# Performance work log

Measured on AMD Instinct MI355X. Metric: run time of the kernel, lower is better.

Reference implementation:

```python
import jax
import jax.numpy as jnp
from jax import lax

D_MODEL = 1024
BATCH = 8
SEQ = 2048
DEPTH = 1

GRID_W = 64
CTX_LEN = 256
POOL_GROUPS = 4
POOL_WINDOWS = (2, 4, 8, 16)
POOL_WIDTH = D_MODEL // 2
POOL_GROUP_DIM = POOL_WIDTH // POOL_GROUPS
RET_HEADS = 8
RET_QK_DIM = D_MODEL // 16
RET_V_DIM = D_MODEL // 8
RET_QK_WIDTH = RET_HEADS * RET_QK_DIM
RET_V_WIDTH = RET_HEADS * RET_V_DIM
RET_CHUNK = 128
K_SCALE = RET_QK_DIM ** -0.5
ROPE_BASE = 10000.0
D_FF = ((8 * D_MODEL + 3 * 256 - 1) // (3 * 256)) * 256
EPS = 1e-6

P_OFF = 0
Q_OFF = P_OFF + POOL_WIDTH
K_OFF = Q_OFF + RET_QK_WIDTH
V_OFF = K_OFF + RET_QK_WIDTH
G_OFF = V_OFF + RET_V_WIDTH
GA_OFF = G_OFF + RET_V_WIDTH
GB_OFF = GA_OFF + D_MODEL
IN_WIDTH = GB_OFF + D_MODEL


def rms_norm(x, gain):
    xf = x.astype(jnp.float32)
    y = xf * lax.rsqrt(jnp.mean(xf * xf, axis=-1, keepdims=True) + EPS)
    return (y * gain.astype(jnp.float32)).astype(x.dtype)


def modulate(h, shift, scale):
    return h * (1.0 + scale) + shift


def swiglu(h, w1, w3, w2):
    return (jax.nn.silu(h @ w1) * (h @ w3)) @ w2


def centred_box_mean(u, window, axis):
    n = u.shape[axis]
    cs = jnp.cumsum(u.astype(jnp.float32), axis=axis)
    pad = [(0, 0)] * u.ndim
    pad[axis] = (1, 0)
    cs = jnp.pad(cs, pad)
    pos = jnp.arange(n)
    lo = jnp.clip(pos - window // 2, 0, n)
    hi = jnp.clip(pos + (window - window // 2), 0, n)
    total = jnp.take(cs, hi, axis=axis) - jnp.take(cs, lo, axis=axis)
    shape = [1] * u.ndim
    shape[axis] = n
    count = (hi - lo).astype(jnp.float32).reshape(shape)
    return (total / count).astype(u.dtype)


def pool_mixer(u, rows, w_pool, pool_scale):
    B, L, _ = u.shape
    groups = jnp.split(u, POOL_GROUPS, axis=-1)
    diffs = []
    for g, w in enumerate(POOL_WINDOWS):
        ug = groups[g]
        if rows is None:
            m = centred_box_mean(ug, w, 1)
        else:
            grid = ug.reshape(B, rows, GRID_W, POOL_GROUP_DIM)
            m = centred_box_mean(centred_box_mean(grid, w, 2), w, 1).reshape(B, L, POOL_GROUP_DIM)
        diffs.append(m - ug)
    d = jnp.stack(diffs, axis=2)
    y = jnp.einsum('blgc,gcd->blgd', d, w_pool)
    return y.reshape(B, L, POOL_WIDTH) * pool_scale


def rope_2d(length, dtype):
    t = jnp.arange(length)
    row = (t // GRID_W).astype(jnp.float32)
    col = (t % GRID_W).astype(jnp.float32)
    n_freq = RET_QK_DIM // 4
    inv_freq = ROPE_BASE ** (-jnp.arange(n_freq, dtype=jnp.float32) / n_freq)
    ang = jnp.concatenate([row[:, None] * inv_freq, col[:, None] * inv_freq], axis=-1)
    return jnp.cos(ang).astype(dtype), jnp.sin(ang).astype(dtype)


def apply_rope(t, cos, sin):
    half = t.shape[-1] // 2
    t1, t2 = t[..., :half], t[..., half:]
    cos = cos[None, :, None, :]
    sin = sin[None, :, None, :]
    return jnp.concatenate([t1 * cos - t2 * sin, t1 * sin + t2 * cos], axis=-1)


def chunk_retention(q, k, v, log_gamma, s0, include_diag):
    B, L, H, _ = q.shape
    Dv = v.shape[-1]
    C = RET_CHUNK
    n = L // C
    lg = log_gamma.astype(jnp.float32)
    idx = jnp.arange(C, dtype=jnp.float32)
    diff = idx[:, None] - idx[None, :]
    keep = (diff >= 0) if include_diag else (diff > 0)
    intra = jnp.where(keep[None], jnp.exp(lg[:, None, None] * jnp.maximum(diff, 0.0)[None]), 0.0).astype(q.dtype)
    q_dec = jnp.exp(lg[:, None] * (idx + 1.0)).astype(q.dtype)
    k_dec = jnp.exp(lg[:, None] * (C - 1.0 - idx)).astype(q.dtype)
    c_dec = jnp.exp(lg * C).astype(q.dtype)

    def to_chunks(t):
        return t.reshape(B, n, C, H, t.shape[-1]).transpose(1, 0, 3, 2, 4)

    def step(state, chunk):
        qi, ki, vi = chunk
        scores = jnp.einsum('bhqd,bhkd->bhqk', qi, ki) * intra[None]
        out = (jnp.einsum('bhqk,bhkv->bhqv', scores, vi)
               + jnp.einsum('bhqd,bhdv->bhqv', qi * q_dec[None, :, :, None], state))
        state = (state * c_dec[None, :, None, None]
                 + jnp.einsum('bhkd,bhkv->bhdv', ki * k_dec[None, :, :, None], vi))
        return state, out

    _, out = lax.scan(step, s0, (to_chunks(q), to_chunks(k), to_chunks(v)))
    return out.transpose(1, 0, 3, 2, 4).reshape(B, L, H, Dv)


def bidir_retention(q, k, v, lg_f, lg_b, s_f, s_b):
    y_f = chunk_retention(q, k, v, lg_f, s_f, True)
    y_b = chunk_retention(jnp.flip(q, 1), jnp.flip(k, 1), jnp.flip(v, 1), lg_b, s_b, False)
    return y_f + jnp.flip(y_b, 1)


def context_final_states(k, v, lg_f, lg_b):
    Lc = k.shape[1]
    pos = jnp.arange(Lc, dtype=jnp.float32)
    w_f = jnp.exp(lg_f.astype(jnp.float32)[:, None] * (Lc - 1.0 - pos)).astype(k.dtype)
    w_b = jnp.exp(lg_b.astype(jnp.float32)[:, None] * pos).astype(k.dtype)
    s_f = jnp.einsum('hl,blhd,blhv->bhdv', w_f, k, v)
    s_b = jnp.einsum('hl,blhd,blhv->bhdv', w_b, k, v)
    return s_f, s_b


def head_group_norm(y, gain):
    B, L, H, Dv = y.shape
    yf = y.astype(jnp.float32)
    mu = jnp.mean(yf, axis=-1, keepdims=True)
    var = jnp.mean(jnp.square(yf - mu), axis=-1, keepdims=True)
    yn = ((yf - mu) * lax.rsqrt(var + EPS)).reshape(B, L, H * Dv)
    return (yn * gain.astype(jnp.float32)).astype(y.dtype)


def token_mixers(z, rows, rope, s_f, s_b, lg_f, lg_b, w_pool, pool_scale, gn_w, w_pa, w_rb, w_o):
    B, L, _ = z.shape
    u = z[..., P_OFF:Q_OFF]
    q = z[..., Q_OFF:K_OFF].reshape(B, L, RET_HEADS, RET_QK_DIM)
    k = z[..., K_OFF:V_OFF].reshape(B, L, RET_HEADS, RET_QK_DIM) * K_SCALE
    v = z[..., V_OFF:G_OFF].reshape(B, L, RET_HEADS, RET_V_DIM)
    g = z[..., G_OFF:GA_OFF]
    gate_a = jax.nn.sigmoid(z[..., GA_OFF:GB_OFF])
    gate_b = jax.nn.sigmoid(z[..., GB_OFF:IN_WIDTH])
    branch_a = pool_mixer(u, rows, w_pool, pool_scale) @ w_pa
    if rope is not None:
        q = apply_rope(q, rope[0], rope[1])
        k = apply_rope(k, rope[0], rope[1])
    y = bidir_retention(q, k, v, lg_f, lg_b, s_f, s_b)
    y = head_group_norm(y, gn_w) * jax.nn.silu(g)
    branch_b = y @ w_rb
    return (gate_a * branch_a + gate_b * branch_b) @ w_o


def setup_inputs(seed: int = 0) -> dict:
    key = jax.random.key(seed)
    ks = jax.random.split(key, 21)

    def nrm(k, shape, scale):
        return jax.random.normal(k, shape, jnp.float32) * scale

    decay_logit = jnp.log(2.0 ** (5.0 + jnp.arange(RET_HEADS, dtype=jnp.float32)) - 1.0)
    return {
        'x': nrm(ks[0], (BATCH, SEQ, D_MODEL), 1.0),
        'c': nrm(ks[1], (BATCH, D_MODEL), 1.0),
        'ctx': nrm(ks[2], (BATCH, CTX_LEN, D_MODEL), 1.0),
        'c_ctx': nrm(ks[3], (D_MODEL,), 1.0),
        'w_ada': nrm(ks[4], (DEPTH, D_MODEL, 6 * D_MODEL), 0.5 * D_MODEL ** -0.5),
        'b_ada': nrm(ks[5], (DEPTH, 6 * D_MODEL), 0.01),
        'norm_mix': 1.0 + nrm(ks[6], (DEPTH, D_MODEL), 0.05),
        'norm_ffn': 1.0 + nrm(ks[7], (DEPTH, D_MODEL), 0.05),
        'w_in': nrm(ks[8], (DEPTH, D_MODEL, IN_WIDTH), D_MODEL ** -0.5),
        'w_pool': nrm(ks[9], (DEPTH, POOL_GROUPS, POOL_GROUP_DIM, POOL_GROUP_DIM), POOL_GROUP_DIM ** -0.5),
        'pool_scale': 1.0 + nrm(ks[10], (DEPTH, POOL_WIDTH), 0.1),
        'ret_decay_f': decay_logit + nrm(ks[11], (DEPTH, RET_HEADS), 0.1),
        'ret_decay_b': decay_logit + nrm(ks[12], (DEPTH, RET_HEADS), 0.1),
        'ret_gn_w': 1.0 + nrm(ks[13], (DEPTH, RET_V_WIDTH), 0.05),
        'w_pa': nrm(ks[14], (DEPTH, POOL_WIDTH, D_MODEL), POOL_WIDTH ** -0.5),
        'w_rb': nrm(ks[15], (DEPTH, RET_V_WIDTH, D_MODEL), RET_V_WIDTH ** -0.5),
        'w_o': nrm(ks[16], (DEPTH, D_MODEL, D_MODEL), D_MODEL ** -0.5),
        'w_ff1': nrm(ks[17], (DEPTH, D_MODEL, D_FF), D_MODEL ** -0.5),
        'w_ff3': nrm(ks[18], (DEPTH, D_MODEL, D_FF), D_MODEL ** -0.5),
        'w_ff2': nrm(ks[19], (DEPTH, D_FF, D_MODEL), D_FF ** -0.5),
        'norm_final': 1.0 + nrm(ks[20], (D_MODEL,), 0.05),
    }


def reference(x, c, ctx, c_ctx, w_ada, b_ada, norm_mix, norm_ffn, w_in, w_pool, pool_scale,
              ret_decay_f, ret_decay_b, ret_gn_w, w_pa, w_rb, w_o, w_ff1, w_ff3, w_ff2, norm_final):
    B, L, _ = x.shape
    rows = L // GRID_W
    rope = rope_2d(L, x.dtype)
    silu_c = jax.nn.silu(c)
    silu_cc = jax.nn.silu(c_ctx)
    for l in range(DEPTH):
        update_ctx = l < DEPTH - 1
        mod = silu_c @ w_ada[l] + b_ada[l]
        sh_m, sc_m, g_m, sh_f, sc_f, g_f = [m[:, None, :] for m in jnp.split(mod, 6, axis=-1)]
        mod_c = silu_cc @ w_ada[l] + b_ada[l]
        shc_m, scc_m, gc_m, shc_f, scc_f, gc_f = jnp.split(mod_c, 6, axis=-1)
        lg_f = jax.nn.log_sigmoid(ret_decay_f[l])
        lg_b = jax.nn.log_sigmoid(ret_decay_b[l])
        mixer_params = (lg_f, lg_b, w_pool[l], pool_scale[l], ret_gn_w[l], w_pa[l], w_rb[l], w_o[l])

        hc = modulate(rms_norm(ctx, norm_mix[l]), shc_m, scc_m)
        if update_ctx:
            zc = hc @ w_in[l]
            kc_raw, vc_raw = zc[..., K_OFF:V_OFF], zc[..., V_OFF:G_OFF]
        else:
            kvc = hc @ w_in[l][:, K_OFF:G_OFF]
            kc_raw, vc_raw = kvc[..., :RET_QK_WIDTH], kvc[..., RET_QK_WIDTH:]
        Lc = ctx.shape[1]
        kc = kc_raw.reshape(B, Lc, RET_HEADS, RET_QK_DIM) * K_SCALE
        vc = vc_raw.reshape(B, Lc, RET_HEADS, RET_V_DIM)
        s_f, s_b = context_final_states(kc, vc, lg_f, lg_b)

        h = modulate(rms_norm(x, norm_mix[l]), sh_m, sc_m)
        x = x + g_m * token_mixers(h @ w_in[l], rows, rope, s_f, s_b, *mixer_params)
        h = modulate(rms_norm(x, norm_ffn[l]), sh_f, sc_f)
        x = x + g_f * swiglu(h, w_ff1[l], w_ff3[l], w_ff2[l])

        if update_ctx:
            zero_state = jnp.zeros((B, RET_HEADS, RET_QK_DIM, RET_V_DIM), ctx.dtype)
            ctx = ctx + gc_m * token_mixers(zc, None, None, zero_state, zero_state, *mixer_params)
            hc = modulate(rms_norm(ctx, norm_ffn[l]), shc_f, scc_f)
            ctx = ctx + gc_f * swiglu(hc, w_ff1[l], w_ff3[l], w_ff2[l])
    return rms_norm(x, norm_final)
```

## Files before the change

### kernel.hip

```cpp
#include <hip/hip_runtime.h>
#include <hip/hip_cooperative_groups.h>
#include <cstdio>
#include <cstdint>
namespace cg = cooperative_groups;

#ifndef MK_PER_PHASE
#define MK_PER_PHASE 0
#endif

namespace pg8 {
#define PG8_LAS __attribute__((address_space(3)))
typedef unsigned short bf16_t;
typedef short bf16x8 __attribute__((ext_vector_type(8)));
typedef float f32x4 __attribute__((ext_vector_type(4)));
typedef unsigned u32x4 __attribute__((ext_vector_type(4)));
constexpr int BM = 256, BK = 64, HALF = 128, HTB = HALF * BK * 2  , STAGE_BYTES = 8 * HTB, NXCD = 8, WGM = 8;

__host__ __device__ __forceinline__ int lds_byte(int r, int c) { const int st = (r >> 4) * 2 + (c >> 5), rr = r & 15, cc = c & 31, ob = rr * 64 + cc * 2; return st * 1024 + (ob ^ (((ob >> 9) & 1) << 5)); }
__host__ __device__ __forceinline__ void stage_rc(int b, int& R, int& C) { const int st = b / 1024, sb = b % 1024, swz = sb ^ (((sb >> 9) & 1) << 5); R = (st >> 1) * 16 + swz / 64; C = (st & 1) * 32 + (swz % 64) / 2; }
__host__ __device__ __forceinline__ int perm32(int rho) { const int n = rho >> 4, i = rho & 15; return 8 * (i >> 2) + 4 * n + (i & 3); }

struct Unit { int pm, pn, g; };
struct Gemm { const bf16_t* A; const bf16_t* Bt; const bf16_t* A2; const bf16_t* Bt2; int K;
    __device__ __forceinline__ const char* abase(const Unit& u) const { return (const char*)(u.g ? A2 : A) + (size_t)u.pm * (size_t)(2 * HALF) * K * 2; }
// ... 203 lines not shown
                    *(u32x4*)(rowp + bj * 128) = w; } }
    }
};
template <bool ADD> struct EpiGate {
    static constexpr bool PERM = true, AFTER_DRAIN = false;
    const bf16* Z; int goff; bf16* O;
    __device__ __forceinline__ void operator()(const f32x4 (&acc)[2][2][4][2], const Unit& u, int wr, int wc, int fr, int fq) const {
        const int row0 = u.pm * 256 + wr * 64 + fr, col0 = u.pn * 256 + wc * 32 + 8 * fq;
#pragma unroll
        for (int ai = 0; ai < 2; ++ai) {
            u32x4 gt[4][2], ov[4][2];
#pragma unroll
            for (int m = 0; m < 4; ++m)
#pragma unroll
                for (int bj = 0; bj < 2; ++bj) { const size_t row = (size_t)(row0 + ai * 128 + m * 16); const int col = col0 + bj * 128;
                    gt[m][bj] = *(const u32x4*)(Z + row * INW + goff + col); if (ADD) ov[m][bj] = *(const u32x4*)(O + row * DM + col); }
#pragma unroll
            for (int m = 0; m < 4; ++m)
#pragma unroll
                for (int bj = 0; bj < 2; ++bj) { const size_t row = (size_t)(row0 + ai * 128 + m * 16); const int col = col0 + bj * 128;
                    float g[8], o[8]; unpack8(gt[m][bj], g); if (ADD) unpack8(ov[m][bj], o);
#pragma unroll
                    for (int e = 0; e < 8; ++e) { const float a = acc[ai][bj][m][e >> 2][e & 3]; o[e] = ADD ? (o[e] + g[e] * a) : (g[e] * a); }
                    *(u32x4*)(O + row * DM + col) = pack8(o); }
        }
    }
};
struct EpiRes {
    static constexpr bool PERM = true, AFTER_DRAIN = false;
    const float* base; float* out; const float* mod; int goff;
    __device__ __forceinline__ void operator()(const f32x4 (&acc)[2][2][4][2], const Unit& u, int wr, int wc, int fr, int fq) const {
        const int row0 = u.pm * 256 + wr * 64 + fr, col0 = u.pn * 256 + wc * 32 + 8 * fq, b = u.pm >> 3;
        const float* gp = mod + (size_t)b * MODW + goff + col0;
        f32x4 gv[2][2];
#pragma unroll
        for (int bj = 0; bj < 2; ++bj)
#pragma unroll
            for (int n = 0; n < 2; ++n) gv[bj][n] = *(const f32x4*)(gp + bj * 128 + 4 * n);
#pragma unroll
        for (int ai = 0; ai < 2; ++ai) {
            f32x4 bv[4][2][2];
#pragma unroll
            for (int m = 0; m < 4; ++m)
#pragma unroll
                for (int bj = 0; bj < 2; ++bj)
#pragma unroll
                    for (int n = 0; n < 2; ++n) bv[m][bj][n] = *(const f32x4*)(base + (size_t)(row0 + ai * 128 + m * 16) * DM + col0 + bj * 128 + 4 * n);
#pragma unroll
            for (int m = 0; m < 4; ++m)
#pragma unroll
                for (int bj = 0; bj < 2; ++bj)
#pragma unroll
                    for (int n = 0; n < 2; ++n) *(f32x4*)(out + (size_t)(row0 + ai * 128 + m * 16) * DM + col0 + bj * 128 + 4 * n) = bv[m][bj][n] + gv[bj][n] * acc[ai][bj][m][n];
        }
    }
};
struct EpiSwiglu {
    static constexpr bool PERM = true, AFTER_DRAIN = false;
    bf16* O;
    __device__ __forceinline__ void operator()(const f32x4 (&acc)[2][2][4][2], const Unit& u, int wr, int wc, int fr, int fq) const {
        const int row0 = u.pm * 256 + wr * 64 + fr, col0 = u.pn * 128 + wc * 32 + 8 * fq;
#pragma unroll
        for (int ai = 0; ai < 2; ++ai)
#pragma unroll
            for (int m = 0; m < 4; ++m) { float o[8];
#pragma unroll
                for (int e = 0; e < 8; ++e) o[e] = silu_(acc[ai][0][m][e >> 2][e & 3]) * acc[ai][1][m][e >> 2][e & 3];
                *(u32x4*)(O + (size_t)(row0 + ai * 128 + m * 16) * DFF + col0) = pack8(o); }
    }
};

__device__ __forceinline__ void transpose_item(const float* __restrict__ W, int K, int N, bf16* WT, int mode, LAS float* scr, int item, int lane) {
    const int nblk = N / 32, kb = item / nblk, nb = item % nblk, k0 = 64 * kb, n0 = 32 * nb;
    float tv[32];
#pragma unroll
    for (int i = 0; i < 32; ++i) tv[i] = W[(size_t)(k0 + 2 * i + (lane >> 5)) * N + n0 + (lane & 31)];
#pragma unroll
    for (int i = 0; i < 32; ++i) scr[(2 * i + (lane >> 5)) * 33 + (lane & 31)] = tv[i];
    LDS_WAIT(); asm volatile("" ::: "memory");
    const int c = lane & 7;
    const int drow0 = (mode == 0) ? n0 : (256 * (n0 >> 7) + (n0 & 127) + (mode == 2 ? 128 : 0));
#pragma unroll
    for (int j = 0; j < 4; ++j) { const int n = (lane >> 3) + 8 * j; const LAS float* s = scr + (8 * c) * 33 + n;
        u32x4 o; o.x = pk2(s[0 * 33], s[1 * 33]); o.y = pk2(s[2 * 33], s[3 * 33]); o.z = pk2(s[4 * 33], s[5 * 33]); o.w = pk2(s[6 * 33], s[7 * 33]);
        *(u32x4*)(WT + (size_t)(drow0 + n) * K + k0 + 8 * c) = o; }
    LDS_WAIT(); asm volatile("" ::: "memory");
}
__device__ __forceinline__ void wcomb_item(const float* __restrict__ w_pool, const float* __restrict__ pscale, const float* __restrict__ w_pa, bf16* WcT, int item, int lane) {
    const int g = item >> 7, rem = item & 127, n = (rem >> 3) * 64 + lane, c0 = (rem & 7) * 16;
    float wcol[128];
#pragma unroll
    for (int d = 0; d < 128; ++d) wcol[d] = w_pa[(size_t)(g * 128 + d) * DM + n];
#pragma unroll
    for (int d = 0; d < 128; ++d) wcol[d] *= pscale[g * 128 + d];
    float res[16];
#pragma unroll 2
    for (int cc = 0; cc < 16; ++cc) { const float* wr = w_pool + (size_t)(g * 128 + c0 + cc) * 128; float a0 = 0.f, a1 = 0.f;
#pragma unroll
        for (int d = 0; d < 128; d += 2) { a0 += wr[d] * wcol[d]; a1 += wr[d + 1] * wcol[d + 1]; }
        res[cc] = a0 + a1; }
    u32x4 o0, o1; o0.x = pk2(res[0], res[1]); o0.y = pk2(res[2], res[3]); o0.z = pk2(res[4], res[5]); o0.w = pk2(res[6], res[7]);
    o1.x = pk2(res[8], res[9]); o1.y = pk2(res[10], res[11]); o1.z = pk2(res[12], res[13]); o1.w = pk2(res[14], res[15]);
    bf16* op = WcT + (size_t)n * PWD + g * 128 + c0; *(u32x4*)op = o0; *(u32x4*)(op + 8) = o1;
}
__device__ __forceinline__ void ada_item(const float* __restrict__ cnd, const float* __restrict__ cctx, const float* __restrict__ w_ada, float* MODP, int item, int lane) {
    const int cb = item % 96, kc = item / 96, col = cb * 64 + lane, kb = kc * 64;
    float wv[64];
    const float* wp = w_ada + (size_t)kb * MODW + col;
#pragma unroll
    for (int kk = 0; kk < 64; ++kk) wv[kk] = wp[(size_t)kk * MODW];
    float sv[9], acc[9];
#pragma unroll
    for (int b = 0; b < 9; ++b) { const float x = (b < 8) ? cnd[b * DM + kb + lane] : cctx[kb + lane]; sv[b] = x / (1.f + expf(-x)); acc[b] = 0.f; }
#pragma unroll
    for (int kk = 0; kk < 64; ++kk) {
#pragma unroll
        for (int b = 0; b < 9; ++b) acc[b] += __int_as_float(__builtin_amdgcn_readlane(__float_as_int(sv[b]), kk)) * wv[kk]; }
#pragma unroll
    for (int b = 0; b < 9; ++b) MODP[((size_t)kc * 9 + b) * MODW + col] = acc[b];
}

template <int U> __device__ __forceinline__ void norm_rows_bf16(const float* src0, bf16* dst0, int r, int rend, int rstride, const f32x4 (&gs)[4], const f32x4 (&sh)[4], int lane) {
    for (; r < rend; r += U * rstride) {
        f32x4 v[U][4];
#pragma unroll
        for (int u = 0; u < U; ++u) if (r + u * rstride < rend) {
#pragma unroll
            for (int j = 0; j < 4; ++j) v[u][j] = *(const f32x4*)(src0 + (size_t)(r + u * rstride) * DM + 4 * lane + 256 * j); }
#pragma unroll
        for (int u = 0; u < U; ++u) if (r + u * rstride < rend) {
            float ss = 0.f;
#pragma unroll
            for (int j = 0; j < 4; ++j) ss += (v[u][j].x * v[u][j].x + v[u][j].y * v[u][j].y) + (v[u][j].z * v[u][j].z + v[u][j].w * v[u][j].w);
            const float rstd = rsqrtf(wave_sum(ss) * (1.f / DM) + EPS);
            bf16* dst = dst0 + (size_t)(r + u * rstride) * DM;
#pragma unroll
            for (int j = 0; j < 4; ++j) { const f32x4 o = v[u][j] * rstd * gs[j] + sh[j]; u32x2 w; w.x = pk2(o.x, o.y); w.y = pk2(o.z, o.w); *(u32x2*)(dst + 4 * lane + 256 * j) = w; } }
    }
}
__device__ __forceinline__ void p1_norm(LAS unsigned char* lds, const float* __restrict__ x, const float* __restrict__ ctx, const float* __restrict__ gain, const float* __restrict__ b_ada, const float* MODP,
                                         bf16* H, bf16* HC, int bx, int G, int tid, int wave, int lane) {
    LAS float* tab = (LAS float*)lds;
    const int total = MT + MCX, per = (total + G - 1) / G, r1 = ((bx + 1) * per < total) ? (bx + 1) * per : total;
    int r = bx * per;
    while (r < r1) {
        const int b = (r < MT) ? (r >> 11) : 8, bend = (b < 8) ? (b + 1) * SL : total, rend = (r1 < bend) ? r1 : bend;
        {   const int col = 2 * tid; f32x2_t s = *(const f32x2_t*)(b_ada + col), c = *(const f32x2_t*)(b_ada + DM + col);
#pragma unroll
            for (int kc = 0; kc < NKC; ++kc) { s += *(const f32x2_t*)(MODP + ((size_t)kc * 9 + b) * MODW + col); c += *(const f32x2_t*)(MODP + ((size_t)kc * 9 + b) * MODW + DM + col); }
            const f32x2_t g = *(const f32x2_t*)(gain + col);
            tab[col] = g.x * (1.f + c.x); tab[col + 1] = g.y * (1.f + c.y); tab[DM + col] = s.x; tab[DM + col + 1] = s.y; }
        __syncthreads();
        f32x4 gs[4], sh[4];
#pragma unroll
        for (int j = 0; j < 4; ++j) { gs[j] = *(const LAS f32x4*)(tab + 4 * lane + 256 * j); sh[j] = *(const LAS f32x4*)(tab + DM + 4 * lane + 256 * j); }
        if (b < 8) norm_rows_bf16<3>(x, H, r + wave, rend, NWAVES, gs, sh, lane);
        else norm_rows_bf16<3>(ctx - (size_t)MT * DM, HC - (size_t)MT * DM, r + wave, rend, NWAVES, gs, sh, lane);
        __syncthreads();
        r = rend;
    }
}
__device__ __forceinline__ void p8_norm(const float* x1, const float* __restrict__ gain, const float* MOD, bf16* H2, int bx, int G, int wave, int lane) {
    const int per = (MT + G - 1) / G, r1 = ((bx + 1) * per < MT) ? (bx + 1) * per : MT;
    int r = bx * per;
    while (r < r1) {
        const int b = r >> 11, bend = (b + 1) * SL, rend = (r1 < bend) ? r1 : bend;
        f32x4 gs[4], sh[4];
#pragma unroll
        for (int j = 0; j < 4; ++j) { const int col = 4 * lane + 256 * j;
            const f32x4 s = *(const f32x4*)(MOD + (size_t)b * MODW + 3 * DM + col), c = *(const f32x4*)(MOD + (size_t)b * MODW + 4 * DM + col), g = *(const f32x4*)(gain + col);
            sh[j] = s; gs[j] = g * (c + 1.0f); }
        norm_rows_bf16<4>(x1, H2, r + wave, rend, NWAVES, gs, sh, lane);
        r = rend;
    }
}
__device__ __forceinline__ void p11_norm(float* out, const float* __restrict__ gain, int gw, int NGW, int lane) {
    f32x4 g[4];
#pragma unroll
    for (int j = 0; j < 4; ++j) g[j] = *(const f32x4*)(gain + 4 * lane + 256 * j);
    constexpr int U = 4;
    for (int r = gw; r < MT; r += U * NGW) {
        f32x4 v[U][4];
#pragma unroll
        for (int u = 0; u < U; ++u) if (r + u * NGW < MT) {
#pragma unroll
            for (int j = 0; j < 4; ++j) v[u][j] = *(const f32x4*)(out + (size_t)(r + u * NGW) * DM + 4 * lane + 256 * j); }
#pragma unroll
        for (int u = 0; u < U; ++u) if (r + u * NGW < MT) {
            float ss = 0.f;
#pragma unroll
            for (int j = 0; j < 4; ++j) ss += (v[u][j].x * v[u][j].x + v[u][j].y * v[u][j].y) + (v[u][j].z * v[u][j].z + v[u][j].w * v[u][j].w);
            const float rstd = rsqrtf(wave_sum(ss) * (1.f / DM) + EPS);
            float* p = out + (size_t)(r + u * NGW) * DM;
#pragma unroll
            for (int j = 0; j < 4; ++j) *(f32x4*)(p + 4 * lane + 256 * j) = v[u][j] * rstd * g[j]; }
    }
}

__device__ __forceinline__ int vt_off(int v, int j) { return v * 272 + ((((j >> 3) ^ (v >> 3)) & 15) << 4) + (j & 7) * 2; }
__device__ __forceinline__ void stage_vt(LAS unsigned char* vt, const bf16* vbase, int ld, int tid) {
    const int vseg = tid & 15, j0 = (tid >> 4) * 4;
    u32x4 r[4];
#pragma unroll
    for (int jj = 0; jj < 4; ++jj) r[jj] = *(const u32x4*)(vbase + (size_t)(j0 + jj) * ld + vseg * 8);
#pragma unroll
    for (int e2 = 0; e2 < 4; ++e2) {
        const unsigned a0 = r[0][e2], a1 = r[1][e2], a2 = r[2][e2], a3 = r[3][e2];
        u32x2 lo, hi; lo.x = (a0 & 0xffffu) | (a1 << 16); lo.y = (a2 & 0xffffu) | (a3 << 16); hi.x = (a0 >> 16) | (a1 & 0xffff0000u); hi.y = (a2 >> 16) | (a3 & 0xffff0000u);
        const int v = vseg * 8 + 2 * e2;
        *(LAS u32x2*)(vt + vt_off(v, j0)) = lo; *(LAS u32x2*)(vt + vt_off(v + 1, j0)) = hi;
    }
}
__device__ __forceinline__ void rope_cs(int tok, int f, float& cs, float& sn) {
    const float pos = (float)((f < 16) ? (tok >> 6) : (tok & 63));
    const float ang = pos * ex2(-(float)(f & 15) * 0.8304820237218406f);
    cs = __cosf(ang); sn = __sinf(ang);
}
__device__ __forceinline__ void a_item(LAS unsigned char* lds, const bf16* Z, const bf16* ZC, bf16* AT, float lgf2, float lgb2, int b, int h, int pos, int tid, int wave, int lane) {
    LAS unsigned char* Vt = lds; LAS unsigned char* Kt = lds + 34816;
    const bool lat = pos >= 2; const int c = pos - 2;
    const bf16* kbase = lat ? Z + ((size_t)b * SL + c * 128) * INW + K_OFF + h * DK : ZC + ((size_t)b * LCX + pos * 128) * 1536 + h * DK;
    const bf16* vbase = lat ? Z + ((size_t)b * SL + c * 128) * INW + V_OFF + h * DV : ZC + ((size_t)b * LCX + pos * 128) * 1536 + 512 + h * DV;
    const int ld = lat ? INW : 1536;
    stage_vt(Vt, vbase, ld, tid);
    if (tid < 256) {
        const int tt = tid & 127, dir = tid >> 7, ds = tt & 3, j0 = (tt >> 2) * 4, d0 = ds * 8;
        const float lg2 = dir ? lgb2 : lgf2;
        unsigned p1[8][2], p2[8][2];
#pragma unroll
        for (int jp = 0; jp < 2; ++jp) {
            float o1[2][8], o2[2][8];
#pragma unroll
            for (int q = 0; q < 2; ++q) { const int j = j0 + 2 * jp + q;
                float x1[8], x2[8]; unpack8(*(const u32x4*)(kbase + (size_t)j * ld + d0), x1); unpack8(*(const u32x4*)(kbase + (size_t)j * ld + 32 + d0), x2);
                const float dec = ex2(lg2 * (float)(dir ? j : 127 - j)) * 0.125f;
#pragma unroll
                for (int e = 0; e < 8; ++e) {
                    float a = x1[e], bb = x2[e];
                    if (lat) { float cs, sn; rope_cs(c * 128 + j, d0 + e, cs, sn); const float t1 = a * cs - bb * sn, t2 = a * sn + bb * cs; a = t1; bb = t2; }
                    o1[q][e] = a * dec; o2[q][e] = bb * dec; } }
#pragma unroll
            for (int e = 0; e < 8; ++e) { p1[e][jp] = pk2(o1[0][e], o1[1][e]); p2[e][jp] = pk2(o2[0][e], o2[1][e]); }
        }
#pragma unroll
        for (int e = 0; e < 8; ++e) { u32x2 w1, w2; w1.x = p1[e][0]; w1.y = p1[e][1]; w2.x = p2[e][0]; w2.y = p2[e][1];
            *(LAS u32x2*)(Kt + vt_off(dir * 64 + d0 + e, j0)) = w1; *(LAS u32x2*)(Kt + vt_off(dir * 64 + 32 + d0 + e, j0)) = w2; }
    }
    __syncthreads();
    const int fr = lane & 15, fq = lane >> 4;
    f32x4 acc[8];
#pragma unroll
    for (int ct = 0; ct < 8; ++ct) acc[ct] = (f32x4){0.f, 0.f, 0.f, 0.f};
#pragma unroll
    for (int ks = 0; ks < 4; ++ks) {
        const bf16x8 a = *(const LAS bf16x8*)(Vt + vt_off(16 * wave + fr, 32 * ks + 8 * fq));
#pragma unroll
        for (int ct = 0; ct < 8; ++ct) { const bf16x8 bb = *(const LAS bf16x8*)(Kt + vt_off(16 * ct + fr, 32 * ks + 8 * fq)); acc[ct] = __builtin_amdgcn_mfma_f32_16x16x32_bf16(a, bb, acc[ct], 0, 0, 0); }
    }
    bf16* ob = AT + ((size_t)((b * NH + h) * NPOS + pos)) * 16384;
#pragma unroll
    for (int ct = 0; ct < 8; ++ct)
#pragma unroll
        for (int r = 0; r < 4; ++r) ob[(16 * wave + 4 * fq + r) * 128 + 16 * ct + fr] = f2bf(acc[ct][r]);
    __syncthreads();
}
__device__ __forceinline__ void pool_item(LAS unsigned char* lds, const bf16* Z, bf16* Db, int b, int g, int r, int chh, int tid) {
    LAS float* cs = (LAS float*)lds;
    const int c = tid >> 3, sg = tid & 7, ch0 = g * 128 + chh * 64 + sg * 8, hw = 1 << g;
    const int rlo = (r - hw > 0) ? r - hw : 0, rhi = (r + hw < 32) ? r + hw : 32, clo = (c - hw > 0) ? c - hw : 0, chi = (c + hw < 64) ? c + hw : 64;
    float sum[8], own[8];
#pragma unroll
    for (int e = 0; e < 8; ++e) { sum[e] = 0.f; own[e] = 0.f; }
    for (int rr = rlo; rr < rhi; ++rr) {
        float x[8]; unpack8(*(const u32x4*)(Z + ((size_t)b * SL + rr * 64 + c) * INW + ch0), x);
#pragma unroll
        for (int e = 0; e < 8; ++e) { sum[e] += x[e]; if (rr == r) own[e] = x[e]; }
    }
    *(LAS f32x4*)(cs + c * 68 + sg * 8) = (f32x4){sum[0], sum[1], sum[2], sum[3]}; *(LAS f32x4*)(cs + c * 68 + sg * 8 + 4) = (f32x4){sum[4], sum[5], sum[6], sum[7]};
    __syncthreads();
    f32x4 h0 = (f32x4){0.f, 0.f, 0.f, 0.f}, h1 = h0;
    for (int cc = clo; cc < chi; ++cc) { h0 += *(const LAS f32x4*)(cs + cc * 68 + sg * 8); h1 += *(const LAS f32x4*)(cs + cc * 68 + sg * 8 + 4); }
    const float inv = 1.f / (float)((rhi - rlo) * (chi - clo));
    float o[8];
#pragma unroll
    for (int e = 0; e < 4; ++e) { o[e] = h0[e] * inv - own[e]; o[4 + e] = h1[e] * inv - own[4 + e]; }
    *(u32x4*)(Db + ((size_t)b * SL + r * 64 + c) * PWD + ch0) = pack8(o);
    __syncthreads();
}
__device__ __forceinline__ void scan_item(const bf16* AT, bf16* ST, float lgf2, float lgb2, int bh, int q, int tid) {
    const int e0 = q * 4096 + tid * 8; const bool dirb = ((tid & 15) >= 8);
    const float cd = ex2((dirb ? lgb2 : lgf2) * 128.f);
    const bf16* ab = AT + (size_t)bh * NPOS * 16384 + e0; bf16* sb = ST + (size_t)bh * NCH * 16384 + e0;
    float S[8];
#pragma unroll
    for (int e = 0; e < 8; ++e) S[e] = 0.f;
#pragma unroll
    for (int s = 0; s < NPOS; ++s) {
        if (s >= 2) { const int cc = dirb ? 17 - s : s - 2; *(u32x4*)(sb + (size_t)cc * 16384) = pack8(S); }
        if (s < NPOS - 1) { const int posr = dirb ? (s < 2 ? 1 - s : 19 - s) : s; float a[8]; unpack8(*(const u32x4*)(ab + (size_t)posr * 16384), a);
#pragma unroll
            for (int e = 0; e < 8; ++e) S[e] = cd * S[e] + a[e]; }
    }
}
__device__ __forceinline__ void r3_item(LAS unsigned char* lds, const bf16* Z, const bf16* ST, bf16* YN, const float* __restrict__ gnw, float lgf2, float lgb2,
                                         int b, int h, int c, int tid, int wave, int lane) {
    LAS unsigned char* Qs = lds; LAS unsigned char* Ks = lds + 18432; LAS unsigned char* Vt = lds + 36864; LAS unsigned char* Ps = lds + 71680; LAS unsigned char* Ss = lds + 106496;
    const size_t grow0 = (size_t)b * SL + c * 128;
    {
        const int row = tid >> 2, ds = tid & 3, d0 = ds * 8, tok = c * 128 + row;
        const bf16* zr = Z + (grow0 + row) * INW + h * DK + d0;
        float q1[8], q2[8], k1[8], k2[8];
        unpack8(*(const u32x4*)(zr + Q_OFF), q1); unpack8(*(const u32x4*)(zr + Q_OFF + 32), q2); unpack8(*(const u32x4*)(zr + K_OFF), k1); unpack8(*(const u32x4*)(zr + K_OFF + 32), k2);
        float qa[8], qb[8], ka[8], kb[8];
#pragma unroll
        for (int e = 0; e < 8; ++e) { float cs, sn; rope_cs(tok, d0 + e, cs, sn);
            qa[e] = q1[e] * cs - q2[e] * sn; qb[e] = q1[e] * sn + q2[e] * cs;
            ka[e] = (k1[e] * cs - k2[e] * sn) * 0.125f; kb[e] = (k1[e] * sn + k2[e] * cs) * 0.125f; }
        *(LAS u32x4*)(Qs + row * 144 + d0 * 2) = pack8(qa); *(LAS u32x4*)(Qs + row * 144 + (32 + d0) * 2) = pack8(qb);
        *(LAS u32x4*)(Ks + row * 144 + d0 * 2) = pack8(ka); *(LAS u32x4*)(Ks + row * 144 + (32 + d0) * 2) = pack8(kb);
    }
    stage_vt(Vt, Z + grow0 * INW + V_OFF + h * DV, INW, tid);
    {   const bf16* sp = ST + ((size_t)((b * NH + h) * NCH + c)) * 16384;
#pragma unroll
        for (int i = 0; i < 4; ++i) { const int idx = tid + NTHR * i, v = idx >> 4, seg = idx & 15; *(LAS u32x4*)(Ss + v * 272 + seg * 16) = *(const u32x4*)(sp + v * 128 + seg * 8); } }
    __syncthreads();
    const int fr = lane & 15, fq = lane >> 4, i0 = 16 * wave;
    f32x4 s[8];
#pragma unroll
    for (int ct = 0; ct < 8; ++ct) s[ct] = (f32x4){0.f, 0.f, 0.f, 0.f};
#pragma unroll
    for (int ks = 0; ks < 2; ++ks) {
        const bf16x8 a = *(const LAS bf16x8*)(Qs + (i0 + fr) * 144 + (32 * ks + 8 * fq) * 2);
#pragma unroll
        for (int ct = 0; ct < 8; ++ct) { const bf16x8 bb = *(const LAS bf16x8*)(Ks + (16 * ct + fr) * 144 + (32 * ks + 8 * fq) * 2); s[ct] = __builtin_amdgcn_mfma_f32_16x16x32_bf16(a, bb, s[ct], 0, 0, 0); }
    }
#pragma unroll
    for (int ct = 0; ct < 8; ++ct)
#pragma unroll
        for (int r = 0; r < 4; ++r) { const int i = i0 + 4 * fq + r, j = 16 * ct + fr, df = i - j;
            const float dv = ex2(df >= 0 ? lgf2 * (float)df : lgb2 * (float)(-df));
            *(LAS bf16*)(Ps + i * 272 + j * 2) = f2bf(s[ct][r] * dv); }
    __syncthreads();
    f32x4 o[8];
#pragma unroll
    for (int vt = 0; vt < 8; ++vt) o[vt] = (f32x4){0.f, 0.f, 0.f, 0.f};
#pragma unroll
    for (int ks = 0; ks < 4; ++ks) {
        const bf16x8 a = *(const LAS bf16x8*)(Ps + (i0 + fr) * 272 + (32 * ks + 8 * fq) * 2);
#pragma unroll
        for (int vt = 0; vt < 8; ++vt) { const bf16x8 bb = *(const LAS bf16x8*)(Vt + vt_off(16 * vt + fr, 32 * ks + 8 * fq)); o[vt] = __builtin_amdgcn_mfma_f32_16x16x32_bf16(a, bb, o[vt], 0, 0, 0); }
    }
    {   const int il = i0 + fr; const float dff = ex2(lgf2 * (float)(il + 1)), dbb = ex2(lgb2 * (float)(128 - il));
#pragma unroll
        for (int ks = 0; ks < 4; ++ks) {
            float qv[8]; unpack8(*(const LAS u32x4*)(Qs + il * 144 + (32 * (ks & 1) + 8 * fq) * 2), qv);
            const float dec = (ks < 2) ? dff : dbb;
#pragma unroll
            for (int e = 0; e < 8; ++e) qv[e] *= dec;
            const u32x4 pa = pack8(qv); const bf16x8 a = __builtin_bit_cast(bf16x8, pa);
#pragma unroll
            for (int vt = 0; vt < 8; ++vt) { const bf16x8 bb = *(const LAS bf16x8*)(Ss + (16 * vt + fr) * 272 + (32 * ks + 8 * fq) * 2); o[vt] = __builtin_amdgcn_mfma_f32_16x16x32_bf16(a, bb, o[vt], 0, 0, 0); }
        }
    }
    float gw_[8];
#pragma unroll
    for (int vt = 0; vt < 8; ++vt) gw_[vt] = gnw[h * DV + 16 * vt + fr];
#pragma unroll
    for (int r = 0; r < 4; ++r) {
        float sm = 0.f;
#pragma unroll
        for (int vt = 0; vt < 8; ++vt) sm += o[vt][r];
        sm += __shfl_xor(sm, 1); sm += __shfl_xor(sm, 2); sm += __shfl_xor(sm, 4); sm += __shfl_xor(sm, 8);
        const float mu = sm * (1.f / DV); float vs = 0.f;
#pragma unroll
        for (int vt = 0; vt < 8; ++vt) { const float d = o[vt][r] - mu; vs += d * d; }
        vs += __shfl_xor(vs, 1); vs += __shfl_xor(vs, 2); vs += __shfl_xor(vs, 4); vs += __shfl_xor(vs, 8);
        const float rstd = rsqrtf(vs * (1.f / DV) + EPS);
        const size_t row = grow0 + i0 + 4 * fq + r;
#pragma unroll
        for (int vt = 0; vt < 8; ++vt) { const int col = h * DV + 16 * vt + fr; const float gg = bf1(Z[row * INW + G_OFF + col]);
            YN[row * DM + col] = f2bf((o[vt][r] - mu) * rstd * gw_[vt] * silu_(gg)); }
    }
    __syncthreads();
}

#define XB_TMO      128
#define XB_XCNT(j)  (256  + 64 * (j))
#define XB_XSUB(j)  (1280 + 64 * (j))
#define XB_XGEN(j)  (2304 + 64 * (j))
#define XB_TOP      3328
#define XB_TOPGEN   3392
#define XCD_BAR_WORDS 3456
#define XB_SPIN_CAP (1u << 18)

__device__ __forceinline__ unsigned xb_ld(unsigned* p)              { return __hip_atomic_load(p, __ATOMIC_RELAXED, __HIP_MEMORY_SCOPE_AGENT); }
__device__ __forceinline__ unsigned xb_add(unsigned* p, unsigned v) { return __hip_atomic_fetch_add(p, v, __ATOMIC_RELAXED, __HIP_MEMORY_SCOPE_AGENT); }
__device__ __forceinline__ unsigned xb_xcc_id() { return (unsigned)__builtin_amdgcn_s_getreg((3 << 11) | 20) & 0xFu; }
#define XB_SPIN(cond, bar) do { unsigned _sp = 0; while (cond) { __builtin_amdgcn_s_sleep(1); \
    if ((++_sp & 255u) == 0u) { if (xb_ld(&(bar)[XB_TMO])) break; if (_sp > XB_SPIN_CAP) { atomicAdd(&(bar)[XB_TMO], 1u); break; } } } } while (0)

struct XcdBarrier {
    unsigned* bar; unsigned x;
    volatile LAS unsigned* st;
};

__device__ __forceinline__ XcdBarrier xcd_barrier_post(unsigned* bar, volatile LAS unsigned* st) {
    XcdBarrier b; b.bar = bar; b.x = xb_xcc_id(); b.st = st;
    if (threadIdx.x == 0) (void)xb_add(&bar[XB_XCNT(b.x)], 1u);
    return b;
}
__device__ __forceinline__ void xcd_barrier_complete(unsigned* bar, unsigned x, unsigned& nloc, unsigned& nx) {
    const unsigned G = gridDim.x * gridDim.y * gridDim.z;
    unsigned sum, cnt, mine, sp = 0u;
    for (;;) {
        sum = 0u; cnt = 0u; mine = 0u;
#pragma unroll
        for (unsigned j = 0; j < 16; ++j) { const unsigned c = xb_ld(&bar[XB_XCNT(j)]); sum += c; cnt += (c > 0u) ? 1u : 0u; mine = (j == x) ? c : mine; }
        if (sum == G) break;
        __builtin_amdgcn_s_sleep(1);
        if ((++sp & 255u) == 0u) { if (xb_ld(&bar[XB_TMO])) break; if (sp > XB_SPIN_CAP) { atomicAdd(&bar[XB_TMO], 1u); break; } }
    }
    nloc = mine > 0u ? mine : 1u; nx = cnt > 0u ? cnt : 1u;
}

__device__ __forceinline__ void xcd_barrier(const XcdBarrier& b) {
    asm volatile("s_waitcnt vmcnt(0)" ::: "memory");
    __syncthreads();
    if (threadIdx.x == 0) {
        unsigned* bar = b.bar;
        __builtin_amdgcn_s_waitcnt(0);
        unsigned nloc = b.st[0], nx = b.st[1];
        if (nloc == 0u) { xcd_barrier_complete(bar, b.x, nloc, nx); b.st[0] = nloc; b.st[1] = nx; }
        const unsigned old = xb_add(&bar[XB_XSUB(b.x)], 1u);
        const unsigned gen = old / nloc;
        if (old + 1u == (gen + 1u) * nloc) {
            __builtin_amdgcn_fence(__ATOMIC_RELEASE, "agent");
            asm volatile("s_waitcnt vmcnt(0)" ::: "memory");
            const unsigned og = xb_add(&bar[XB_TOP], 1u);
            const unsigned tg = og / nx;
            if (og + 1u == (tg + 1u) * nx) xb_add(&bar[XB_TOPGEN], 1u);
            else XB_SPIN(xb_ld(&bar[XB_TOPGEN]) == tg, bar);
            __builtin_amdgcn_fence(__ATOMIC_ACQUIRE, "agent");
            xb_add(&bar[XB_XGEN(b.x)], 1u);
            asm volatile("s_waitcnt vmcnt(0)" ::: "memory");
        } else {
            XB_SPIN(xb_ld(&bar[XB_XGEN(b.x)]) == gen, bar);
            __builtin_amdgcn_fence(__ATOMIC_ACQUIRE, "agent");
            asm volatile("s_waitcnt vmcnt(0)" ::: "memory");
        }
    }
    __syncthreads();
}

struct Args { const float* in[21]; float* out; unsigned char* ws; int ph_lo, ph_hi; };
__global__ void __launch_bounds__(NTHR) mk_fwd(Args args) {
    extern __shared__ __attribute__((aligned(16))) unsigned char lds_raw[];
    LAS unsigned char* lds = (LAS unsigned char*)lds_raw;
    cg::grid_group grid = cg::this_grid();
    const int tid = threadIdx.x, lane = tid & 63, wave = __builtin_amdgcn_readfirstlane(tid >> 6);
    const int G = gridDim.x, bx = blockIdx.x, gw = bx * NWAVES + wave, NGW = G * NWAVES;
    const float* x = args.in[0]; const float* cnd = args.in[1]; const float* ctx = args.in[2]; const float* cctx = args.in[3];
    const float* w_ada = args.in[4]; const float* b_ada = args.in[5]; const float* norm_mix = args.in[6]; const float* norm_ffn = args.in[7];
    const float* w_in = args.in[8]; const float* w_pool = args.in[9]; const float* pscale = args.in[10]; const float* dec_f = args.in[11]; const float* dec_b = args.in[12];
    const float* gn_w = args.in[13]; const float* w_pa = args.in[14]; const float* w_rb = args.in[15]; const float* w_o = args.in[16];
    const float* w_ff1 = args.in[17]; const float* w_ff3 = args.in[18]; const float* w_ff2 = args.in[19]; const float* norm_final = args.in[20];
    float* out = args.out; unsigned char* ws = args.ws;
    bf16* W13T = (bf16*)(ws + WS_W13); bf16* W2T = (bf16*)(ws + WS_W2); bf16* WcT = (bf16*)(ws + WS_WCOMB); bf16* WrbT = (bf16*)(ws + WS_WRB); bf16* WoT = (bf16*)(ws + WS_WO);
    float* MODP = (float*)(ws + WS_MODP); float* MOD = (float*)(ws + WS_MOD);
    bf16* Z = (bf16*)(ws + WS_Z); bf16* WinT = (bf16*)(ws + WS_WIN); bf16* H = (bf16*)(ws + WS_H); bf16* HC = (bf16*)(ws + WS_HC); bf16* ZC = (bf16*)(ws + WS_ZC);
    bf16* Db = (bf16*)(ws + WS_D); bf16* ST = (bf16*)(ws + WS_ST); bf16* MG = (bf16*)(ws + WS_MERGED); bf16* H2 = (bf16*)(ws + WS_H2); bf16* HMID = (bf16*)(ws + WS_HMID);
    bf16* AT = (bf16*)out; bf16* YN = (bf16*)out;
    const int lo = args.ph_lo, hi = args.ph_hi;
    const bool one_launch = (hi - lo) > 1;
    volatile LAS unsigned* xst = (volatile LAS unsigned*)(lds + LDS_BYTES - 64);
    unsigned* xbar = (unsigned*)ws;
    if (one_launch) {
        if (tid == 0) { xst[0] = 0u; xst[1] = 0u; }
        if (bx == 0) for (int i = tid; i < XCD_BAR_WORDS; i += NTHR) __hip_atomic_store(xbar + i, 0u, __ATOMIC_RELAXED, __HIP_MEMORY_SCOPE_AGENT);
        __syncthreads();
    }
    XcdBarrier xb; xb.bar = xbar; xb.x = 0; xb.st = xst;
#define IN(k) (lo <= (k) && (k) < hi)
#define SEAM(k) do { if (IN(k) && IN((k) + 1)) { if ((k) == 0) { grid.sync(); xb = xcd_barrier_post(xbar, xst); } else xcd_barrier(xb); } } while (0)

    if (IN(0)) for (int rep_ = 0; rep_ < REPS[0]; ++rep_) {
        LAS float* scr = (LAS float*)(lds + wave * 16384);
        constexpr int I_ADA = 96 * NKC, I_WC = 512, I_IN = (DM / 64) * (INW / 32), I_F1 = (DM / 64) * (DFF / 32), I_F2 = (DFF / 64) * (DM / 32), I_SQ = (DM / 64) * (DM / 32);
        constexpr int NIT = I_ADA + I_WC + I_IN + 2 * I_F1 + I_F2 + 2 * I_SQ;
        for (int it = gw; it < NIT; it += NGW) {
            int r = it;
            if (r < I_ADA) { ada_item(cnd, cctx, w_ada, MODP, r, lane); continue; } r -= I_ADA;
            if (r < I_WC) { wcomb_item(w_pool, pscale, w_pa, WcT, r, lane); continue; } r -= I_WC;
            if (r < I_IN) { transpose_item(w_in, DM, INW, WinT, 0, scr, r, lane); continue; } r -= I_IN;
            if (r < I_F1) { transpose_item(w_ff1, DM, DFF, W13T, 1, scr, r, lane); continue; } r -= I_F1;
            if (r < I_F1) { transpose_item(w_ff3, DM, DFF, W13T, 2, scr, r, lane); continue; } r -= I_F1;
            if (r < I_F2) { transpose_item(w_ff2, DFF, DM, W2T, 0, scr, r, lane); continue; } r -= I_F2;
            if (r < I_SQ) { transpose_item(w_rb, DM, DM, WrbT, 0, scr, r, lane); continue; } r -= I_SQ;
            transpose_item(w_o, DM, DM, WoT, 0, scr, r, lane);
        }
    }
    SEAM(0);
    if (IN(1)) for (int rep_ = 0; rep_ < REPS[1]; ++rep_) {
        p1_norm(lds, x, ctx, norm_mix, b_ada, MODP, H, HC, bx, G, tid, wave, lane);
        for (int i = bx * NTHR + tid; i < 9 * MODW; i += G * NTHR) { float s = b_ada[i % MODW];
#pragma unroll
            for (int kc = 0; kc < NKC; ++kc) s += MODP[(size_t)kc * 9 * MODW + i];
            MOD[i] = s; }
    }
    SEAM(1);
    if (IN(2)) for (int rep_ = 0; rep_ < REPS[2]; ++rep_) {
        pg8::Gemm g{H, WinT, HC, WinT + (size_t)K_OFF * DM, DM}; pg8::StaticOrder S; S.init(MT, INW, G, bx, MCX, 1536);
        EpiZ E{Z, ZC};
        pg8::gemm_phase<EpiZ, pg8::StaticOrder, true, true>(lds, g, S, E);
    }
    SEAM(2);
    if (IN(3)) for (int rep_ = 0; rep_ < REPS[3]; ++rep_) {
        constexpr int N_A = NB * NH * NPOS, N_P = NB * 4 * 32 * 2;
        for (int it = bx; it < N_A + N_P; it += G) {
            if (it < N_A) { const int bh = it / NPOS, pos = it % NPOS, b = bh >> 3, h = bh & 7;
                a_item(lds, Z, ZC, AT, log2_sigmoid(dec_f[h]), log2_sigmoid(dec_b[h]), b, h, pos, tid, wave, lane); }
            else { const int r_ = it - N_A, g = 3 - (r_ >> 9), rem = r_ & 511, b = rem >> 6, rr = (rem >> 1) & 31, chh = rem & 1;
                pool_item(lds, Z, Db, b, g, rr, chh, tid); }
        }
    }
    SEAM(3);
    if (IN(4)) for (int rep_ = 0; rep_ < REPS[4]; ++rep_) {
        for (int it = bx; it < NB * NH * 4; it += G) { const int bh = it >> 2, q = it & 3, h = bh & 7;
            scan_item(AT, ST, log2_sigmoid(dec_f[h]), log2_sigmoid(dec_b[h]), bh, q, tid); }
    }
    SEAM(4);
    if (IN(5)) for (int rep_ = 0; rep_ < REPS[5]; ++rep_) {
        for (int it = bx; it < NB * NH * NCH; it += G) { const int bh = it >> 4, c = it & 15, b = bh >> 3, h = bh & 7;
            r3_item(lds, Z, ST, YN, gn_w, log2_sigmoid(dec_f[h]), log2_sigmoid(dec_b[h]), b, h, c, tid, wave, lane); }
    }
    SEAM(5);
    if (IN(6)) for (int rep_ = 0; rep_ < REPS[6]; ++rep_) {
        { pg8::Gemm g{Db, WcT, Db, WcT, PWD}; pg8::StaticOrder S; S.init(MT, DM, G, bx); EpiGate<false> E{Z, GA_OFF, MG};
          pg8::gemm_phase<EpiGate<false>, pg8::StaticOrder, true, true>(lds, g, S, E); }
        { pg8::Gemm g{YN, WrbT, YN, WrbT, DM}; pg8::StaticOrder S; S.init(MT, DM, G, bx); EpiGate<true> E{Z, GB_OFF, MG};
          pg8::gemm_phase<EpiGate<true>, pg8::StaticOrder, true, true>(lds, g, S, E); }
    }
    SEAM(6);
    if (IN(7)) for (int rep_ = 0; rep_ < REPS[7]; ++rep_) {
        pg8::Gemm g{MG, WoT, MG, WoT, DM}; pg8::StaticOrder S; S.init(MT, DM, G, bx); EpiRes E{x, out, MOD, 2 * DM};
        pg8::gemm_phase<EpiRes, pg8::StaticOrder, true, true>(lds, g, S, E);
    }
    SEAM(7);
    if (IN(8)) for (int rep_ = 0; rep_ < REPS[8]; ++rep_) p8_norm(out, norm_ffn, MOD, H2, bx, G, wave, lane);
    SEAM(8);
    if (IN(9)) for (int rep_ = 0; rep_ < REPS[9]; ++rep_) {
        pg8::Gemm g{H2, W13T, H2, W13T, DM}; pg8::StaticOrder S; S.init(MT, 2 * DFF, G, bx); EpiSwiglu E{HMID};
        pg8::gemm_phase<EpiSwiglu, pg8::StaticOrder, true, true>(lds, g, S, E);
    }
    SEAM(9);
    if (IN(10)) for (int rep_ = 0; rep_ < REPS[10]; ++rep_) {
        pg8::Gemm g{HMID, W2T, HMID, W2T, DFF}; pg8::StaticOrder S; S.init(MT, DM, G, bx); EpiRes E{out, out, MOD, 5 * DM};
        pg8::gemm_phase<EpiRes, pg8::StaticOrder, true, true>(lds, g, S, E);
    }
    SEAM(10);
    if (IN(11)) p11_norm(out, norm_final, gw, NGW, lane);
#undef IN
#undef SEAM
}

extern "C" void kernel_launch(void* const* d_in, const int* in_sizes, int n_in, void* d_out, int out_size, void* d_ws, size_t ws_size, hipStream_t stream) {
    static int grid = 0;
    if (grid == 0) {
        if (n_in != 21 || out_size != MT * DM || ws_size < WS_END) { fprintf(stderr, "kernel_launch: unexpected problem (n_in %d, out %d, ws %zu)\n", n_in, out_size, ws_size); grid = -1; return; }
        int dev = 0, cus = 0, per_cu = 0;
        (void)hipGetDevice(&dev); (void)hipDeviceGetAttribute(&cus, hipDeviceAttributeMultiprocessorCount, dev);
        if (hipFuncSetAttribute((const void*)mk_fwd, hipFuncAttributeMaxDynamicSharedMemorySize, LDS_BYTES) != hipSuccess) { fprintf(stderr, "kernel_launch: hipFuncSetAttribute failed\n"); grid = -1; return; }
        if (hipOccupancyMaxActiveBlocksPerMultiprocessor(&per_cu, (const void*)mk_fwd, NTHR, LDS_BYTES) != hipSuccess || per_cu < 1) per_cu = 1;
        (void)hipGetLastError();
        if (cus <= 0) cus = 256;
        grid = cus * per_cu;
    }
    if (grid < 0) return;
    Args a{};
    for (int i = 0; i < 21; ++i) a.in[i] = (const float*)d_in[i];
    a.out = (float*)d_out; a.ws = (unsigned char*)d_ws;
#if MK_PER_PHASE
    for (int p = 0; p < NPHASE; ++p) { a.ph_lo = p; a.ph_hi = p + 1; hipLaunchKernelGGL(mk_fwd, dim3(grid), dim3(NTHR), LDS_BYTES, stream, a); }
#else
    a.ph_lo = 0; a.ph_hi = NPHASE;
    void* kargs[] = {(void*)&a};
    hipError_t e = hipLaunchCooperativeKernel((const void*)mk_fwd, dim3(grid), dim3(NTHR), kargs, LDS_BYTES, stream);
    if (e != hipSuccess) fprintf(stderr, "kernel_launch: cooperative launch failed: %s (grid %d)\n", hipGetErrorString(e), grid);
#endif
}
```

Before: 897.1 us.

## Prefetch next retention chunk inputs into registers and coalesce gated output writes

The retention chunk phase now loads the next work item's Q/K/V rows into registers while the current item computes, and issues the state and gate loads early. The mid-item workgroup barrier is replaced by a waitcnt only. The gated normalised output is staged through LDS so the global stores become 16-byte vectors instead of scattered bf16 scalars. The aim is to hide global-load latency and cut uncoalesced traffic, at the cost of more VGPRs live across items, which may reduce occupancy. The barrier removal assumes each wave reads only P rows it wrote itself.

```diff
diff --git a/kernel.hip b/kernel.hip
--- a/kernel.hip
+++ b/kernel.hip
@@ -529,15 +529,43 @@
             for (int e = 0; e < 8; ++e) S[e] = cd * S[e] + a[e]; }
     }
 }
-__device__ __forceinline__ void r3_item(LAS unsigned char* lds, const bf16* Z, const bf16* ST, bf16* YN, const float* __restrict__ gnw, float lgf2, float lgb2,
-                                         int b, int h, int c, int tid, int wave, int lane) {
+#define WG_BARRIER() do { asm volatile("s_waitcnt lgkmcnt(0)" ::: "memory"); __builtin_amdgcn_s_barrier(); asm volatile("" ::: "memory"); } while (0)
+struct R3Pre { u32x4 q1, q2, k1, k2, v[4]; };
+__device__ __forceinline__ void r3_load(R3Pre& p, const bf16* Z, const bf16* ST, int it, int tid, int wave, int lane) {
+    const int bh = it >> 4, c = it & 15, b = bh >> 3, h = bh & 7; const size_t grow0 = (size_t)b * SL + c * 128;
+    {   const bf16* zr = Z + (grow0 + (tid >> 2)) * INW + h * DK + (tid & 3) * 8;
+        p.q1 = *(const u32x4*)(zr + Q_OFF); p.q2 = *(const u32x4*)(zr + Q_OFF + 32); p.k1 = *(const u32x4*)(zr + K_OFF); p.k2 = *(const u32x4*)(zr + K_OFF + 32); }
+    {   const bf16* vb = Z + (grow0 + (tid >> 4) * 4) * INW + V_OFF + h * DV + (tid & 15) * 8;
+#pragma unroll
+        for (int jj = 0; jj < 4; ++jj) p.v[jj] = *(const u32x4*)(vb + (size_t)jj * INW); }
+}
+__device__ __forceinline__ void vt_write(LAS unsigned char* vt, const u32x4 (&r)[4], int tid) {
+    const int vseg = tid & 15, j0 = (tid >> 4) * 4;
+#pragma unroll
+    for (int e2 = 0; e2 < 4; ++e2) {
+        const unsigned a0 = r[0][e2], a1 = r[1][e2], a2 = r[2][e2], a3 = r[3][e2];
+        u32x2 lo, hi; lo.x = (a0 & 0xffffu) | (a1 << 16); lo.y = (a2 & 0xffffu) | (a3 << 16); hi.x = (a0 >> 16) | (a1 & 0xffff0000u); hi.y = (a2 >> 16) | (a3 & 0xffff0000u);
+        const int v = vseg * 8 + 2 * e2;
+        *(LAS u32x2*)(vt + vt_off(v, j0)) = lo; *(LAS u32x2*)(vt + vt_off(v + 1, j0)) = hi;
+    }
+}
+__device__ __forceinline__ void r3_item(LAS unsigned char* lds, R3Pre& pre, const bf16* Z, const bf16* ST, bf16* YN, const float* __restrict__ gnw, const float* __restrict__ dec_f, const float* __restrict__ dec_b,
+                                         int it, int nxt, int tid, int wave, int lane) {
+    asm volatile("" : "+v"(tid), "+v"(lane));
     LAS unsigned char* Qs = lds; LAS unsigned char* Ks = lds + 18432; LAS unsigned char* Vt = lds + 36864; LAS unsigned char* Ps = lds + 71680; LAS unsigned char* Ss = lds + 106496;
+    const int bh = it >> 4, c = it & 15, b = bh >> 3, h = bh & 7;
+    const float lgf2 = log2_sigmoid(dec_f[h]), lgb2 = log2_sigmoid(dec_b[h]);
     const size_t grow0 = (size_t)b * SL + c * 128;
+    u32x4 stv[4], gcur[4];
+    {   const bf16* sp = ST + ((size_t)(bh * NCH + c)) * 16384;
+#pragma unroll
+        for (int i = 0; i < 4; ++i) { const int idx = tid + NTHR * i; stv[i] = *(const u32x4*)(sp + (idx >> 4) * 128 + (idx & 15) * 8); } }
+#pragma unroll
+    for (int i = 0; i < 4; ++i) { const int idx = lane + 64 * i; gcur[i] = *(const u32x4*)(Z + (grow0 + 16 * wave + (idx >> 4)) * INW + G_OFF + h * DV + (idx & 15) * 8); }
     {
-        const int row = tid >> 2, ds = tid & 3, d0 = ds * 8, tok = c * 128 + row;
-        const bf16* zr = Z + (grow0 + row) * INW + h * DK + d0;
+        const int row = tid >> 2, d0 = (tid & 3) * 8, tok = c * 128 + row;
         float q1[8], q2[8], k1[8], k2[8];
-        unpack8(*(const u32x4*)(zr + Q_OFF), q1); unpack8(*(const u32x4*)(zr + Q_OFF + 32), q2); unpack8(*(const u32x4*)(zr + K_OFF), k1); unpack8(*(const u32x4*)(zr + K_OFF + 32), k2);
+        unpack8(pre.q1, q1); unpack8(pre.q2, q2); unpack8(pre.k1, k1); unpack8(pre.k2, k2);
         float qa[8], qb[8], ka[8], kb[8];
 #pragma unroll
         for (int e = 0; e < 8; ++e) { float cs, sn; rope_cs(tok, d0 + e, cs, sn);
@@ -546,11 +574,11 @@
         *(LAS u32x4*)(Qs + row * 144 + d0 * 2) = pack8(qa); *(LAS u32x4*)(Qs + row * 144 + (32 + d0) * 2) = pack8(qb);
         *(LAS u32x4*)(Ks + row * 144 + d0 * 2) = pack8(ka); *(LAS u32x4*)(Ks + row * 144 + (32 + d0) * 2) = pack8(kb);
     }
-    stage_vt(Vt, Z + grow0 * INW + V_OFF + h * DV, INW, tid);
-    {   const bf16* sp = ST + ((size_t)((b * NH + h) * NCH + c)) * 16384;
-#pragma unroll
-        for (int i = 0; i < 4; ++i) { const int idx = tid + NTHR * i, v = idx >> 4, seg = idx & 15; *(LAS u32x4*)(Ss + v * 272 + seg * 16) = *(const u32x4*)(sp + v * 128 + seg * 8); } }
-    __syncthreads();
+    vt_write(Vt, pre.v, tid);
+#pragma unroll
+    for (int i = 0; i < 4; ++i) { const int idx = tid + NTHR * i; *(LAS u32x4*)(Ss + (idx >> 4) * 272 + (idx & 15) * 16) = stv[i]; }
+    if (nxt >= 0) r3_load(pre, Z, ST, nxt, tid, wave, lane);
+    WG_BARRIER();
     const int fr = lane & 15, fq = lane >> 4, i0 = 16 * wave;
     f32x4 s[8];
 #pragma unroll
@@ -567,7 +595,7 @@
         for (int r = 0; r < 4; ++r) { const int i = i0 + 4 * fq + r, j = 16 * ct + fr, df = i - j;
             const float dv = ex2(df >= 0 ? lgf2 * (float)df : lgb2 * (float)(-df));
             *(LAS bf16*)(Ps + i * 272 + j * 2) = f2bf(s[ct][r] * dv); }
-    __syncthreads();
+    asm volatile("s_waitcnt lgkmcnt(0)" ::: "memory");
     f32x4 o[8];
 #pragma unroll
     for (int vt = 0; vt < 8; ++vt) o[vt] = (f32x4){0.f, 0.f, 0.f, 0.f};
@@ -603,14 +631,18 @@
         for (int vt = 0; vt < 8; ++vt) { const float d = o[vt][r] - mu; vs += d * d; }
         vs += __shfl_xor(vs, 1); vs += __shfl_xor(vs, 2); vs += __shfl_xor(vs, 4); vs += __shfl_xor(vs, 8);
         const float rstd = rsqrtf(vs * (1.f / DV) + EPS);
-        const size_t row = grow0 + i0 + 4 * fq + r;
-#pragma unroll
-        for (int vt = 0; vt < 8; ++vt) { const int col = h * DV + 16 * vt + fr; const float gg = bf1(Z[row * INW + G_OFF + col]);
-            YN[row * DM + col] = f2bf((o[vt][r] - mu) * rstd * gw_[vt] * silu_(gg)); }
-    }
-    __syncthreads();
-}
-
+#pragma unroll
+        for (int vt = 0; vt < 8; ++vt) *(LAS bf16*)(Ps + (i0 + 4 * fq + r) * 272 + (16 * vt + fr) * 2) = f2bf((o[vt][r] - mu) * rstd * gw_[vt]);
+    }
+    asm volatile("s_waitcnt lgkmcnt(0)" ::: "memory");
+#pragma unroll
+    for (int i = 0; i < 4; ++i) { const int idx = lane + 64 * i, row = i0 + (idx >> 4), seg = idx & 15;
+        float y[8], g[8]; unpack8(*(const LAS u32x4*)(Ps + row * 272 + seg * 16), y); unpack8(gcur[i], g);
+#pragma unroll
+        for (int e = 0; e < 8; ++e) y[e] *= silu_(g[e]);
+        *(u32x4*)(YN + (grow0 + row) * DM + h * DV + seg * 8) = pack8(y); }
+    WG_BARRIER();
+}
 #define XB_TMO      128
 #define XB_XCNT(j)  (256  + 64 * (j))
 #define XB_XSUB(j)  (1280 + 64 * (j))
@@ -757,8 +789,10 @@
     }
     SEAM(4);
     if (IN(5)) for (int rep_ = 0; rep_ < REPS[5]; ++rep_) {
-        for (int it = bx; it < NB * NH * NCH; it += G) { const int bh = it >> 4, c = it & 15, b = bh >> 3, h = bh & 7;
-            r3_item(lds, Z, ST, YN, gn_w, log2_sigmoid(dec_f[h]), log2_sigmoid(dec_b[h]), b, h, c, tid, wave, lane); }
+        constexpr int N_R = NB * NH * NCH;
+        R3Pre pre; int it = bx;
+        if (it < N_R) r3_load(pre, Z, ST, it, tid, wave, lane);
+        while (it < N_R) { const int nx = it + G; r3_item(lds, pre, Z, ST, YN, gn_w, dec_f, dec_b, it, nx < N_R ? nx : -1, tid, wave, lane); it = nx; }
     }
     SEAM(5);
     if (IN(6)) for (int rep_ = 0; rep_ < REPS[6]; ++rep_) {
```

Measured after the change: 865.3 us. 3.5% less time.
